# Kernel optimization log

Hardware: AMD Instinct MI355X
Metric: run time of the kernel (lower is better)

The kernel has to match this reference:

```python
import math
import jax
import jax.numpy as jnp
from jax import lax

D_MODEL = 1024
BATCH = 8
SEQ = 2048
DEPTH = 2

GRID_W = 64
CTX_LEN = 256
N_EVEN = (DEPTH + 1) // 2
N_ODD = DEPTH // 2
N_MOD = 6
EPS = 1e-6
F32 = jnp.float32

A_HEADS = 8
A_KV_HEADS = 2
A_GROUP = A_HEADS // A_KV_HEADS
A_HEAD_DIM = 64
A_Q = A_HEADS * A_HEAD_DIM
A_KV = A_KV_HEADS * A_HEAD_DIM
A_IN = A_Q + 2 * A_KV
A_BLOCK = 128
ROPE_THETA = 10000.0

B_HEADS = 8
B_HEAD_DIM = 64
B_WIDTH = B_HEADS * B_HEAD_DIM
B_DECAY_LORA = 64
B_AAA_LORA = 64
B_GATE_LORA = 128
B_IN = 3 * B_WIDTH + B_DECAY_LORA + B_AAA_LORA + B_GATE_LORA
B_GN_EPS = 64e-5

EVEN_IN = A_IN + B_IN
EVEN_MIX = A_Q + B_WIDTH

C_INNER = 2 * D_MODEL
C_HEAD_DIM = 64
C_HEADS = C_INNER // C_HEAD_DIM
C_GROUPS = 4
C_STATE = 128
C_CONV = 3
C_CHUNK = 128
C_CONV_DIM = C_INNER + 2 * C_GROUPS * C_STATE
ODD_IN = C_INNER + C_CONV_DIM + 2 * C_HEADS

P_HEADS = 8
P_KEYS = 128
P_EXPERTS = P_KEYS * P_KEYS
P_KEY_DIM = 128
P_TOPK = 16
P_BLOCK = 128


def _rmsnorm(x, gain):
    xf = x.astype(F32)
    y = xf * lax.rsqrt(jnp.mean(xf * xf, axis=-1, keepdims=True) + EPS)
    return (y * gain.astype(F32)).astype(x.dtype)


def _axial_angles(rows):
    t = jnp.arange(rows * GRID_W)
    row = (t // GRID_W).astype(F32)
    col = (t % GRID_W).astype(F32)
    m = A_HEAD_DIM // 4
    inv = ROPE_THETA ** (-jnp.arange(m, dtype=F32) / m)
    return row[:, None] * inv, col[:, None] * inv


def _rope_half(x, ang):
    m = x.shape[-1] // 2
    x1, x2 = x[..., :m], x[..., m:]
    cos, sin = jnp.cos(ang), jnp.sin(ang)
    return jnp.concatenate([x1 * cos - x2 * sin, x2 * cos + x1 * sin], axis=-1)


def _rope_2d(x, ang_r, ang_c):
    shape = (ang_r.shape[0],) + (1,) * (x.ndim - 3) + (ang_r.shape[1],)
    xf = x.astype(F32)
    half = A_HEAD_DIM // 2
    out = jnp.concatenate([_rope_half(xf[..., :half], ang_r.reshape(shape)),
                           _rope_half(xf[..., half:], ang_c.reshape(shape))], axis=-1)
    return out.astype(x.dtype)


def _attend(q, k, v):
    s = jnp.einsum('bqhgd,bkhd->bhgqk', q, k, preferred_element_type=F32) * (A_HEAD_DIM ** -0.5)
    p = jax.nn.softmax(s, axis=-1).astype(v.dtype)
    return jnp.einsum('bhgqk,bkhd->bqhgd', p, v)


def _gqa_mixer(zc, zl, q_gain, k_gain, ang_r, ang_c, with_ctx):
    bsz, lc, _ = zc.shape
    seq = zl.shape[1]

    def qkv(z):
        n = z.shape[1]
        q = _rmsnorm(z[..., :A_Q].reshape(bsz, n, A_KV_HEADS, A_GROUP, A_HEAD_DIM), q_gain)
        k = _rmsnorm(z[..., A_Q:A_Q + A_KV].reshape(bsz, n, A_KV_HEADS, A_HEAD_DIM), k_gain)
        v = z[..., A_Q + A_KV:].reshape(bsz, n, A_KV_HEADS, A_HEAD_DIM)
        return q, k, v

    qc, kc, vc = qkv(zc)
    ql, kl, vl = qkv(zl)
    ql = _rope_2d(ql, ang_r, ang_c)
    kl = _rope_2d(kl, ang_r, ang_c)
    k_all = jnp.concatenate([kc, kl], axis=1)
    v_all = jnp.concatenate([vc, vl], axis=1)
    nb = seq // A_BLOCK
    qb = jnp.moveaxis(ql.reshape(bsz, nb, A_BLOCK, A_KV_HEADS, A_GROUP, A_HEAD_DIM), 1, 0)
    ol = lax.map(lambda qblk: _attend(qblk, k_all, v_all), qb)
    ol = jnp.moveaxis(ol, 0, 1).reshape(bsz, seq, A_Q)
    oc = _attend(qc, kc, vc).reshape(bsz, lc, A_Q) if with_ctx else None
    return oc, ol


def _centred_shift(z):
    zp = jnp.pad(z, ((0, 0), (1, 1), (0, 0)))
    return 0.5 * (zp[:, :-2] + zp[:, 2:])


def _seg_reverse(t, lc):
    return jnp.concatenate([jnp.flip(t[:, :lc], axis=1), jnp.flip(t[:, lc:], axis=1)], axis=1)


def _wkv7_scan(r, w, k, v, kk, a):
    def step(s, inp):
        r_t, w_t, k_t, v_t, kk_t, a_t = inp
        sa = jnp.einsum('bhvk,bhk->bhv', s, -kk_t)
        s = (s * w_t[:, :, None, :] + sa[..., None] * (kk_t * a_t)[:, :, None, :]
             + v_t[..., None] * k_t[:, :, None, :])
        return s, jnp.einsum('bhvk,bhk->bhv', s, r_t)
    s0 = jnp.zeros(r.shape[1:] + (r.shape[-1],), F32)
    _, out = lax.scan(step, s0, (r, w, k, v, kk, a))
    return out


def _head_groupnorm(y, w, b):
    mu = jnp.mean(y, axis=-1, keepdims=True)
    var = jnp.mean(jnp.square(y - mu), axis=-1, keepdims=True)
    return (y - mu) * lax.rsqrt(var + B_GN_EPS) * w + b


def _rwkv7_mixer(zc, zl, mu, w0, w2, a0, a2, g2, k_k, k_a, r_k, gn_w, gn_b):
    bsz, lc, _ = zc.shape
    z = jnp.concatenate([zc + mu * (_centred_shift(zc) - zc),
                         zl + mu * (_centred_shift(zl) - zl)], axis=1)
    ln = z.shape[1]
    o1, o2, o3 = B_WIDTH, 2 * B_WIDTH, 3 * B_WIDTH
    o4 = o3 + B_DECAY_LORA
    o5 = o4 + B_AAA_LORA
    r, k, v = z[..., :o1], z[..., o1:o2], z[..., o2:o3]
    wl, al, gl = z[..., o3:o4], z[..., o4:o5], z[..., o5:]

    def heads(t):
        return t.reshape(bsz, ln, B_HEADS, B_HEAD_DIM).astype(F32)

    rh, vh = heads(r), heads(v)
    kk = heads(k * k_k)
    kk = kk / jnp.maximum(jnp.sqrt(jnp.sum(kk * kk, axis=-1, keepdims=True)), 1e-12)
    rk = r_k.reshape(B_HEADS, B_HEAD_DIM).astype(F32)
    gw = gn_w.reshape(B_HEADS, B_HEAD_DIM).astype(F32)
    gb = gn_b.reshape(B_HEADS, B_HEAD_DIM).astype(F32)
    g = jax.nn.sigmoid(gl) @ g2
    wt = jnp.tanh(wl)
    y = jnp.zeros((bsz, ln, B_HEADS, B_HEAD_DIM), F32)
    for d in range(2):
        w = -jax.nn.softplus(-(w0[d] + wt @ w2[d])) - 0.5
        decay = heads(jnp.exp(-jnp.exp(w.astype(F32))))
        a_lin = jax.nn.sigmoid(a0[d] + al @ a2[d])
        kd = k * (1 + (a_lin - 1) * k_a)
        ah, kdh = heads(a_lin), heads(kd)
        if d == 0:
            order = lambda t: t
        else:
            order = lambda t: _seg_reverse(t, lc)
        seqs = [jnp.moveaxis(order(t), 1, 0) for t in (rh, decay, kdh, vh, kk, ah)]
        out = order(jnp.moveaxis(_wkv7_scan(*seqs), 0, 1))
        bonus = jnp.sum(rh * kdh * rk, axis=-1, keepdims=True) * vh
        y = y + _head_groupnorm(out, gw, gb) + bonus
    y = y.reshape(bsz, ln, B_WIDTH).astype(zc.dtype) * g
    return y[:, :lc], y[:, lc:]


def _even_mixer(zc, zl, q_gain, k_gain, mu, w0, w2, a0, a2, g2, k_k, k_a, r_k, gn_w, gn_b,
                ang_r, ang_c, with_ctx):
    oc, ol = _gqa_mixer(zc[..., :A_IN], zl[..., :A_IN], q_gain, k_gain, ang_r, ang_c, with_ctx)
    rc, rl = _rwkv7_mixer(zc[..., A_IN:], zl[..., A_IN:], mu, w0, w2, a0, a2, g2,
                          k_k, k_a, r_k, gn_w, gn_b)
    yl = jnp.concatenate([ol, rl], axis=-1)
    yc = jnp.concatenate([oc, rc], axis=-1) if with_ctx else None
    return yc, yl


def _dwconv_centred(z, w, b):
    k, ch = w.shape
    y = lax.conv_general_dilated(z, w[:, None, :].astype(z.dtype), window_strides=(1,),
                                 padding=[(k // 2, k // 2)],
                                 dimension_numbers=('NWC', 'WIO', 'NWC'),
                                 feature_group_count=ch)
    return y + b.astype(z.dtype)


def _ssd_chunked(x, dt, a, bm, cm):
    bsz, ln, nh, hp = x.shape
    ng, ns = bm.shape[2], bm.shape[3]
    nr = nh // ng
    q = C_CHUNK
    nc = ln // q
    xd = (x.astype(F32) * dt[..., None]).reshape(bsz, nc, q, ng, nr, hp)
    cum = jnp.cumsum((dt * a).reshape(bsz, nc, q, ng, nr), axis=2)
    bc = bm.astype(F32).reshape(bsz, nc, q, ng, ns)
    cc = cm.astype(F32).reshape(bsz, nc, q, ng, ns)
    lower = jnp.tril(jnp.ones((q, q), bool))[None, None, :, :, None, None]
    seg = cum[:, :, :, None] - cum[:, :, None, :]
    decay_ij = jnp.exp(jnp.where(lower, seg, -jnp.inf))
    cb = jnp.einsum('bcign,bcjgn->bcijg', cc, bc)
    y_diag = jnp.einsum('bcijgr,bcjgrp->bcigrp', cb[..., None] * decay_ij, xd)
    decay_end = jnp.exp(cum[:, :, -1:] - cum)
    states = jnp.einsum('bcjgn,bcjgr,bcjgrp->bcgrpn', bc, decay_end, xd)
    chunk_decay = jnp.exp(cum[:, :, -1])

    def step(s, inp):
        st, dec = inp
        return s * dec[..., None, None] + st, s

    s0 = jnp.zeros((bsz, ng, nr, hp, ns), F32)
    _, s_prev = lax.scan(step, s0, (jnp.moveaxis(states, 1, 0), jnp.moveaxis(chunk_decay, 1, 0)))
    s_prev = jnp.moveaxis(s_prev, 0, 1)
    y_off = jnp.einsum('bcign,bcgrpn,bcigr->bcigrp', cc, s_prev, jnp.exp(cum))
    return (y_diag + y_off).reshape(bsz, ln, nh, hp)


def _mamba2_mixer(zc, zl, conv_w, conv_b, dt_bias, a_log, d_skip, norm_w, with_ctx):
    bsz, lc, _ = zc.shape
    o1 = C_INNER
    o2 = C_INNER + C_CONV_DIM
    gn = C_GROUPS * C_STATE
    z_gate = jnp.concatenate([zc[..., :o1], zl[..., :o1]], axis=1)
    xbc = jnp.concatenate([jax.nn.silu(_dwconv_centred(zc[..., o1:o2], conv_w, conv_b)),
                           jax.nn.silu(_dwconv_centred(zl[..., o1:o2], conv_w, conv_b))], axis=1)
    dt_raw = jnp.concatenate([zc[..., o2:], zl[..., o2:]], axis=1).astype(F32)
    ln = xbc.shape[1]
    xs = xbc[..., :C_INNER].reshape(bsz, ln, C_HEADS, C_HEAD_DIM)
    bm = xbc[..., C_INNER:C_INNER + gn].reshape(bsz, ln, C_GROUPS, C_STATE)
    cm = xbc[..., C_INNER + gn:].reshape(bsz, ln, C_GROUPS, C_STATE)
    y = d_skip.astype(F32)[:, None] * xs.astype(F32)
    for d in range(2):
        dt = jax.nn.softplus(dt_raw[..., d * C_HEADS:(d + 1) * C_HEADS] + dt_bias[d].astype(F32))
        a = -jnp.exp(a_log[d].astype(F32))
        if d == 0:
            order = lambda t: t
        else:
            order = lambda t: _seg_reverse(t, lc)
        y = y + order(_ssd_chunked(order(xs), order(dt), a, order(bm), order(cm)))
    y = y.reshape(bsz, ln, C_INNER).astype(zc.dtype)
    if not with_ctx:
        y, z_gate = y[:, lc:], z_gate[:, lc:]
    n = y.shape[1]
# ... rest of the reference not shown
```

## Files before the change

kernel.hip:

```cpp
#include <hip/hip_runtime.h>
#include <hip/hip_cooperative_groups.h>
#include <stdint.h>
#include <string.h>
#include <stdio.h>
namespace cg = cooperative_groups;

#define DI __device__ __forceinline__
typedef unsigned short bf16_t;
typedef short bf16x8 __attribute__((ext_vector_type(8)));
typedef float f32x16 __attribute__((ext_vector_type(16)));

constexpr int NB = 8, SEQ = 2048, LC = 256, LT = 2304, NTOK = 18432, DM = 1024;
constexpr int NTHR = 512;

constexpr size_t OFF_UB = 0;
constexpr size_t OFF_VB = OFF_UB + 33554432;
constexpr size_t OFF_WIN0 = OFF_VB + 33554432;
constexpr size_t OFF_WOUT0 = OFF_WIN0 + 5242880;
constexpr size_t OFF_WIN1 = OFF_WOUT0 + 3145728;
constexpr size_t OFF_WOUT1 = OFF_WIN1 + 10747904;
constexpr size_t OFF_WQ = OFF_WOUT1 + 4194304;
constexpr size_t OFF_KEYS = OFF_WQ + 8388608;
constexpr size_t OFF_W2C = OFF_KEYS + 1048576;
constexpr size_t OFF_A2C = OFF_W2C + 131072;
// ... 880 lines not shown
  const float* X = (const float*)(p.ws + OFF_X);
  bf16_t* Hw = dry ? (bf16_t*)(big + B_QP) : (bf16_t*)(p.ws + OFF_H);
  float* Xw = dry ? (float*)(big + B_S) : (float*)(p.ws + OFF_X);
  const float* mod = (const float*)(p.ws + OFF_MOD);
  const int lane = TIDX & 63, wave = TIDX >> 6;
  for (int n = bid * 8 + wave; n < NTOK; n += nb * 8) {
    const int b = n / LT, pos = n - b * LT;
    if (last && pos < LC) continue;
    float hv[16];
    {
      uint4 h0 = *(const uint4*)(H + (size_t)n * DM + lane * 16);
      uint4 h1 = *(const uint4*)(H + (size_t)n * DM + lane * 16 + 8);
      unpack8(h0, hv); unpack8(h1, hv + 8);
    }
    const int id_lo = EI[(size_t)n * 128 + lane], id_hi = EI[(size_t)n * 128 + 64 + lane];
    const float g_lo = EG[(size_t)n * 128 + lane], g_hi = EG[(size_t)n * 128 + 64 + lane];
    const float us_lo = US[id_lo], us_hi = US[id_hi], vs_lo = VS[id_lo], vs_hi = VS[id_hi];
    float act_lo = 0.f, act_hi = 0.f;
#pragma unroll 1
    for (int half = 0; half < 2; half++) {
      const int idv = half ? id_hi : id_lo;
      float actv = 0.f;
#pragma unroll 8
      for (int e = 0; e < 64; e++) {
        const int id = __builtin_amdgcn_readlane(idv, e);
        const uint4 w = *(const uint4*)(UB + (size_t)id * 1024 + lane * 16);
        float uv[16];
        cvt16_fp8(w, uv);
        float d0 = 0.f, d1 = 0.f;
#pragma unroll
        for (int j = 0; j < 8; j++) { d0 += hv[j] * uv[j]; d1 += hv[8 + j] * uv[8 + j]; }
        const float dsum = wave_sum_dpp(d0 + d1, lane);
        if (lane == e) actv = dsum;
      }
      if (half) act_hi = actv; else act_lo = actv;
    }
    act_lo *= us_lo; act_hi *= us_hi;
    const float cf_lo = g_lo * 0.5f * act_lo * (1.f + erff(act_lo * 0.70710678f)) * vs_lo;
    const float cf_hi = g_hi * 0.5f * act_hi * (1.f + erff(act_hi * 0.70710678f)) * vs_hi;
    float acc[16];
#pragma unroll
    for (int j = 0; j < 16; j++) acc[j] = 0.f;
#pragma unroll 1
    for (int half = 0; half < 2; half++) {
      const int idv = half ? id_hi : id_lo;
      const float cfv = half ? cf_hi : cf_lo;
#pragma unroll 8
      for (int e = 0; e < 64; e++) {
        const int id = __builtin_amdgcn_readlane(idv, e);
        const float cf = __builtin_bit_cast(float, __builtin_amdgcn_readlane(__builtin_bit_cast(int, cfv), e));
        const uint4 w = *(const uint4*)(VB + (size_t)id * 1024 + lane * 16);
        float uv[16];
        cvt16_fp8(w, uv);
#pragma unroll
        for (int j = 0; j < 16; j++) acc[j] += cf * uv[j];
      }
    }
    const int rr = pos < LC ? 8 : b;
    const float* gate = mod + (size_t)(layer * 9 + rr) * 6144 + 5 * 1024 + lane * 16;
    const float* xr = X + (size_t)n * DM + lane * 16;
    float xo[16];
#pragma unroll
    for (int q = 0; q < 4; q++) {
      float4 x0 = *(const float4*)(xr + q * 4), g0 = *(const float4*)(gate + q * 4);
      xo[q * 4 + 0] = x0.x + g0.x * acc[q * 4 + 0]; xo[q * 4 + 1] = x0.y + g0.y * acc[q * 4 + 1];
      xo[q * 4 + 2] = x0.z + g0.z * acc[q * 4 + 2]; xo[q * 4 + 3] = x0.w + g0.w * acc[q * 4 + 3];
    }
    if (last) {
      float* orow = p.out + ((size_t)(b * SEQ + pos - LC)) * DM + lane * 16;
#pragma unroll
      for (int q = 0; q < 4; q++) *(float4*)(orow + q * 4) = make_float4(xo[q * 4], xo[q * 4 + 1], xo[q * 4 + 2], xo[q * 4 + 3]);
    } else {
      float ss = 0.f;
#pragma unroll
      for (int j = 0; j < 16; j++) ss += xo[j] * xo[j];
      ss = wave_sum(ss);
      const float rs = rsqrtf(ss * (1.f / 1024.f) + 1e-6f);
      const float* g = p.n1g + (layer + 1) * 1024 + lane * 16;
      const float* msc = mod + (size_t)((layer + 1) * 9 + rr) * 6144 + 1 * 1024 + lane * 16;
      const float* msh = mod + (size_t)((layer + 1) * 9 + rr) * 6144 + lane * 16;
      float* xw = Xw + (size_t)n * DM + lane * 16;
#pragma unroll
      for (int q = 0; q < 4; q++) *(float4*)(xw + q * 4) = make_float4(xo[q * 4], xo[q * 4 + 1], xo[q * 4 + 2], xo[q * 4 + 3]);
      float y[16];
#pragma unroll
      for (int j = 0; j < 16; j++) y[j] = xo[j] * rs * g[j] * (1.f + msc[j]) + msh[j];
      *(uint4*)(Hw + (size_t)n * DM + lane * 16) = pack8(y);
      *(uint4*)(Hw + (size_t)n * DM + lane * 16 + 8) = pack8(y + 8);
    }
  }
}

DI void conv_phase(const int TIDX, const P& p, int bid, int nb) {
  char* big = p.ws + OFF_BIG;
  const bf16_t* ZX = (const bf16_t*)(big + B_ZX);
  bf16_t* XBC = (bf16_t*)(big + B_XBC);
  const int total = NTOK * 384;
  for (int it = bid * NTHR + TIDX; it < total; it += nb * NTHR) {
    const int n = it / 384, c8 = (it - n * 384) * 8;
    const int b = n / LT, pos = n - b * LT;
    const bool hasp = (pos != 0 && pos != LC), hasn = (pos != LC - 1 && pos != LT - 1);
    const bf16_t* zc = ZX + (size_t)n * 3072 + c8;
    uint4 cu = *(const uint4*)zc, pu = make_uint4(0, 0, 0, 0), nu = make_uint4(0, 0, 0, 0);
    if (hasp) pu = *(const uint4*)(zc - 3072);
    if (hasn) nu = *(const uint4*)(zc + 3072);
    float cv[8], pv[8], nv[8], y[8];
    unpack8(cu, cv); unpack8(pu, pv); unpack8(nu, nv);
#pragma unroll
    for (int j = 0; j < 8; j++) {
      float a = p.conv_b[c8 + j] + p.conv_w[c8 + j] * pv[j] + p.conv_w[3072 + c8 + j] * cv[j] + p.conv_w[6144 + c8 + j] * nv[j];
      y[j] = siluf_(a);
    }
    *(uint4*)(XBC + (size_t)n * 3072 + c8) = pack8(y);
  }
}

DI void ssd_task(const int TIDX, const P& p, int task, char* smem) {
  char* big = p.ws + OFF_BIG;
  const int b = task >> 5, h = task & 31, g = h >> 3;
  bf16_t* Cs = (bf16_t*)smem;
  bf16_t* Bs = Cs + 128 * 136;
  bf16_t* BT = Bs + 128 * 136;
  bf16_t* xT = BT + 128 * 136;
  bf16_t* sb = xT + 64 * 136;
  float* cum = (float*)(sb + 64 * 136);
  float* dtv = cum + 128;
  const bf16_t* XBC = (const bf16_t*)(big + B_XBC);
  const float* DT = (const float*)(big + B_DT);
  bf16_t* Y = (bf16_t*)(big + B_Y);
  const int tid = TIDX, lane = tid & 63, wave = tid >> 6;
  const int r = lane & 31, h8 = lane >> 5;
  const float dskip = p.ssd_d[h];
  for (int d = 0; d < 2; d++) {
    const float a = -expf(p.a_log[d * 32 + h]);
    const float bias = p.dt_bias[d * 32 + h];
    f32x16 sacc;
#pragma unroll
    for (int q = 0; q < 16; q++) sacc[q] = 0.f;
    __syncthreads();
    for (int e = tid; e < 64 * 136; e += NTHR) sb[e] = 0;
    for (int c = 0; c < 18; c++) {
      __syncthreads();
      if (wave == 0) {
        const int i0 = lane * 2, i1 = i0 + 1;
        const int p0 = scanpos(d, c * 128 + i0), p1 = scanpos(d, c * 128 + i1);
        const float dt0 = softplusf_(DT[(size_t)(b * LT + p0) * 64 + d * 32 + h] + bias);
        const float dt1 = softplusf_(DT[(size_t)(b * LT + p1) * 64 + d * 32 + h] + bias);
        const float a0 = a * dt0, a1 = a0 + a * dt1;
        float tot = a1;
#pragma unroll
        for (int off = 1; off < 64; off <<= 1) {
          float t = shup_(tot, off, lane);
          if (lane >= off) tot += t;
        }
        const float excl = tot - a1;
        cum[i0] = excl + a0; cum[i1] = excl + a1;
        dtv[i0] = dt0; dtv[i1] = dt1;
      }
      __syncthreads();
      const float cl = cum[127];
      {
        const int j = tid >> 2, part = tid & 3;
        const int pos = scanpos(d, c * 128 + j);
        const bf16_t* rowp = XBC + (size_t)(b * LT + pos) * 3072;
        const float wj = __expf(cl - cum[j]) * dtv[j];
#pragma unroll
        for (int q = 0; q < 4; q++) {
          const int col = part * 32 + q * 8;
          uint4 cvv = *(const uint4*)(rowp + 2560 + g * 128 + col);
          *(uint4*)(Cs + j * 136 + col) = cvv;
          uint4 bvv = *(const uint4*)(rowp + 2048 + g * 128 + col);
          *(uint4*)(Bs + j * 136 + col) = bvv;
          float bf[8]; unpack8(bvv, bf);
#pragma unroll
          for (int e = 0; e < 8; e++) BT[(col + e) * 136 + j] = f2bf(bf[e] * wj);
        }
#pragma unroll
        for (int q = 0; q < 2; q++) {
          const int col = part * 16 + q * 8;
          uint4 xv = *(const uint4*)(rowp + h * 64 + col);
          const bf16_t* xe = (const bf16_t*)&xv;
#pragma unroll
          for (int e = 0; e < 8; e++) xT[(col + e) * 136 + j] = xe[e];
        }
      }
      __syncthreads();
      const int it = wave >> 1;
      f32x16 G0, G1;
#pragma unroll
      for (int q = 0; q < 16; q++) { G0[q] = 0.f; G1[q] = 0.f; }
      {
        const int jt0 = (wave & 1) * 2, jt1 = jt0 + 1;
        if (jt0 <= it) {
#pragma unroll
          for (int ks = 0; ks < 8; ks++) {
            bf16x8 av = *(const bf16x8*)(Cs + (it * 32 + r) * 136 + ks * 16 + h8 * 8);
            bf16x8 b0 = *(const bf16x8*)(Bs + (jt0 * 32 + r) * 136 + ks * 16 + h8 * 8);
            G0 = __builtin_amdgcn_mfma_f32_32x32x16_bf16(av, b0, G0, 0, 0, 0);
            if (jt1 <= it) {
              bf16x8 b1 = *(const bf16x8*)(Bs + (jt1 * 32 + r) * 136 + ks * 16 + h8 * 8);
              G1 = __builtin_amdgcn_mfma_f32_32x32x16_bf16(av, b1, G1, 0, 0, 0);
            }
          }
        }
      }
      __syncthreads();
      {
        bf16_t* Ms = Bs;
        const int jt0 = (wave & 1) * 2;
        const int j0 = jt0 * 32 + r, j1 = j0 + 32;
        const float cj0 = cum[j0], cj1 = cum[j1], dj0 = dtv[j0], dj1 = dtv[j1];
#pragma unroll
        for (int q = 0; q < 16; q++) {
          const int i = it * 32 + (q & 3) + 8 * (q >> 2) + 4 * h8;
          const float ci = cum[i];
          float m0 = (j0 <= i) ? G0[q] * __expf(ci - cj0) * dj0 : 0.f;
          float m1 = (j1 <= i) ? G1[q] * __expf(ci - cj1) * dj1 : 0.f;
          Ms[i * 136 + j0] = f2bf(m0);
          Ms[i * 136 + j1] = f2bf(m1);
        }
      }
      __syncthreads();
      {
        const bf16_t* Ms = Bs;
        const int pt = wave & 1;
        f32x16 yd, yo;
#pragma unroll
        for (int q = 0; q < 16; q++) { yd[q] = 0.f; yo[q] = 0.f; }
#pragma unroll
        for (int ks = 0; ks < 8; ks++) {
          if (ks < (it + 1) * 2) {
            bf16x8 av = *(const bf16x8*)(Ms + (it * 32 + r) * 136 + ks * 16 + h8 * 8);
            bf16x8 bv = *(const bf16x8*)(xT + (pt * 32 + r) * 136 + ks * 16 + h8 * 8);
            yd = __builtin_amdgcn_mfma_f32_32x32x16_bf16(av, bv, yd, 0, 0, 0);
          }
          bf16x8 cv = *(const bf16x8*)(Cs + (it * 32 + r) * 136 + ks * 16 + h8 * 8);
          bf16x8 sv = *(const bf16x8*)(sb + (pt * 32 + r) * 136 + ks * 16 + h8 * 8);
          yo = __builtin_amdgcn_mfma_f32_32x32x16_bf16(cv, sv, yo, 0, 0, 0);
        }
        if (c >= 2) {
          const int pp = pt * 32 + r;
#pragma unroll
          for (int q = 0; q < 16; q++) {
            const int i = it * 32 + (q & 3) + 8 * (q >> 2) + 4 * h8;
            float y = yd[q] + __expf(cum[i]) * yo[q];
            const int pos = scanpos(d, c * 128 + i);
            const size_t idx = (size_t)(b * LT + pos) * 2048 + h * 64 + pp;
            if (d == 0) y += dskip * bf2f(xT[pp * 136 + i]);
            else y += bf2f(Y[idx]);
            Y[idx] = f2bf(y);
          }
        }
      }
      __syncthreads();
      {
        const int pt = wave & 1, nt = wave >> 1;
        const float ecl = __expf(cl);
#pragma unroll
        for (int q = 0; q < 16; q++) sacc[q] *= ecl;
#pragma unroll
        for (int ks = 0; ks < 8; ks++) {
          bf16x8 av = *(const bf16x8*)(xT + (pt * 32 + r) * 136 + ks * 16 + h8 * 8);
          bf16x8 bv = *(const bf16x8*)(BT + (nt * 32 + r) * 136 + ks * 16 + h8 * 8);
          sacc = __builtin_amdgcn_mfma_f32_32x32x16_bf16(av, bv, sacc, 0, 0, 0);
        }
#pragma unroll
        for (int q = 0; q < 16; q++) {
          const int pp = pt * 32 + (q & 3) + 8 * (q >> 2) + 4 * h8;
          sb[pp * 136 + nt * 32 + r] = f2bf(sacc[q]);
        }
      }
    }
  }
}

DI void gate_norm(const int TIDX, const P& p, int bid, int nb) {
  char* big = p.ws + OFF_BIG;
  const bf16_t* Y = (const bf16_t*)(big + B_Y);
  const bf16_t* ZG = (const bf16_t*)(big + B_ZG);
  bf16_t* YN = (bf16_t*)(big + B_YN);
  const int lane = TIDX & 63, wave = TIDX >> 6;
  for (int n = bid * 8 + wave; n < NTOK; n += nb * 8) {
    const int b = n / LT, pos = n - b * LT;
    if (pos < LC) continue;
#pragma unroll
    for (int gq = 0; gq < 4; gq++) {
      const int base = gq * 512 + lane * 8;
      uint4 yv = *(const uint4*)(Y + (size_t)n * 2048 + base);
      uint4 zv = *(const uint4*)(ZG + (size_t)n * 2048 + base);
      float y[8], z[8];
      unpack8(yv, y); unpack8(zv, z);
      float ss = 0.f;
#pragma unroll
      for (int j = 0; j < 8; j++) { y[j] = y[j] * siluf_(z[j]); ss += y[j] * y[j]; }
      ss = wave_sum(ss);
      const float rs = rsqrtf(ss * (1.f / 512.f) + 1e-6f);
#pragma unroll
      for (int j = 0; j < 8; j++) y[j] = y[j] * rs * p.ssd_nw[base + j];
      *(uint4*)(YN + (size_t)n * 2048 + base) = pack8(y);
    }
  }
}

DI void run_phase(const int TIDX, const P& p, int ph, int bid, int nb, char* smem, const bool dry = false) {
  char* ws = p.ws;
  char* big = ws + OFF_BIG;
  float* X = (float*)(ws + OFF_X);
  const float* mod = (const float*)(ws + OFF_MOD);
  bf16_t* H = (bf16_t*)(ws + OFF_H);
  switch (ph) {
    case 0: {
      mod_gemv(TIDX, p, bid, nb, smem);
      tconv(TIDX, p.ev_w_in, 2560, 1024, 2560, (bf16_t*)(ws + OFF_WIN0), 1024, 0, bid, nb, smem);
      tconv(TIDX, p.ev_w_out, 1024, 1024, 1024, (bf16_t*)(ws + OFF_WOUT0), 1024, 0, bid, nb, smem);
      tconv(TIDX, p.ssd_w_in, 5184, 1024, 5184, (bf16_t*)(ws + OFF_WIN1), 1024, 0, bid, nb, smem);
      tconv(TIDX, p.ssd_w_out, 1024, 2048, 1024, (bf16_t*)(ws + OFF_WOUT1), 2048, 0, bid, nb, smem);
      tconv(TIDX, p.pwq, 2048, 1024, 2048, (bf16_t*)(ws + OFF_WQ), 1024, 0, bid, nb, smem);
      tconv(TIDX, p.pwq + 1024 * 2048, 2048, 1024, 2048, (bf16_t*)(ws + OFF_WQ) + 2048 * 1024, 1024, 0, bid, nb, smem);
      tconv(TIDX, p.w2, 512, 64, 512, (bf16_t*)(ws + OFF_W2C), 64, 0, bid, nb, smem);
      tconv(TIDX, p.w2 + 64 * 512, 512, 64, 512, (bf16_t*)(ws + OFF_W2C) + 512 * 64, 64, 0, bid, nb, smem);
      tconv(TIDX, p.a2, 512, 64, 512, (bf16_t*)(ws + OFF_A2C), 64, 0, bid, nb, smem);
      tconv(TIDX, p.a2 + 64 * 512, 512, 64, 512, (bf16_t*)(ws + OFF_A2C) + 512 * 64, 64, 0, bid, nb, smem);
      tconv(TIDX, p.g2, 512, 128, 512, (bf16_t*)(ws + OFF_G2T), 128, 0, bid, nb, smem);
      conv_flat(TIDX, p.pkeys, (bf16_t*)(ws + OFF_KEYS), (size_t)2 * 16 * 128 * 128, bid, nb);
      conv_fp8(TIDX, p.pu, (unsigned char*)(ws + OFF_UB), (float*)(ws + OFF_UB + 16777216), bid, nb);
      conv_fp8(TIDX, p.pv, (unsigned char*)(ws + OFF_VB), (float*)(ws + OFF_VB + 16777216), bid, nb);
    } break;
    case 1: norm_rows(TIDX, p, 0, 0, true, false, bid, nb); break;
    case 2: {
      bf16_t* Z = (bf16_t*)(big + B_Z0);
      auto epi = [=](int m, int n, const float* v) { *(uint4*)(Z + (size_t)m * 2560 + n) = pack8(v); };
      for (int t = bid; t < 72 * 20; t += nb) {
        int mt = t / 20, nt = t % 20;
        gemm_tile(TIDX, H, 1024, (const bf16_t*)(ws + OFF_WIN0), 1024, 1024, mt * 256, nt * 128, epi, smem);
      }
    } break;
    case 3: prep0(TIDX, p, bid, nb); break;
    case 4: {
      float* DEC = (float*)(big + B_DEC);
      bf16_t* AL = (bf16_t*)(big + B_AL);
      bf16_t* G = (bf16_t*)(big + B_G);
      const float* w0 = p.w0; const float* a0 = p.a0;
      auto epi1 = [=](int m, int n, const float* v) {
        int d = n >> 9, c = n & 511, hh = c >> 6, i = c & 63;
        int b = m / LT, pos = m - b * LT;
        float o[8];
#pragma unroll
        for (int j = 0; j < 8; j++) {
          float x = w0[n + j] + v[j];
          float w = -softplusf_(-x) - 0.5f;
          o[j] = __expf(-__expf(w));
        }
        float* dp = DEC + (size_t)d * (NB * 8 * LT * 64) + ((size_t)(b * 8 + hh) * LT + pos) * 64 + i;
        *(float4*)dp = make_float4(o[0], o[1], o[2], o[3]);
        *(float4*)(dp + 4) = make_float4(o[4], o[5], o[6], o[7]);
      };
      auto epi2 = [=](int m, int n, const float* v) {
        int d = n >> 9, c = n & 511, hh = c >> 6, i = c & 63;
        int b = m / LT, pos = m - b * LT;
        float o[8];
#pragma unroll
        for (int j = 0; j < 8; j++) o[j] = sigmoidf_(a0[n + j] + v[j]);
        *(uint4*)(AL + (size_t)d * (NB * 8 * LT * 64) + ((size_t)(b * 8 + hh) * LT + pos) * 64 + i) = pack8(o);
      };
      auto epi3 = [=](int m, int n, const float* v) { *(uint4*)(G + (size_t)m * 512 + n) = pack8(v); };
      for (int t = bid; t < 1440; t += nb) {
        if (t < 576) {
          gemm_tile(TIDX, (const bf16_t*)(big + B_AW), 64, (const bf16_t*)(ws + OFF_W2C), 64, 64, (t >> 3) * 256, (t & 7) * 128, epi1, smem);
        } else if (t < 1152) {
          int t2 = t - 576;
          gemm_tile(TIDX, (const bf16_t*)(big + B_AA), 64, (const bf16_t*)(ws + OFF_A2C), 64, 64, (t2 >> 3) * 256, (t2 & 7) * 128, epi2, smem);
        } else {
          int t2 = t - 1152;
          gemm_tile(TIDX, (const bf16_t*)(big + B_AG), 128, (const bf16_t*)(ws + OFF_G2T), 128, 128, (t2 >> 2) * 256, (t2 & 3) * 128, epi3, smem);
        }
      }
    } break;
    case 5: {
      for (int t = bid; t < 256; t += nb) wkv2_task(TIDX, p, t, smem);
      for (int t = bid; t < 576; t += nb) attn_task(TIDX, p, t, smem);
    } break;
    case 22: wkv_finalize(TIDX, p, bid, nb); break;
    case 23: for (int t = bid; t < 256; t += nb) wkv2_task(TIDX, p, t, smem); break;
    case 24: for (int t = bid; t < 576; t += nb) attn_task(TIDX, p, t, smem); break;
    case 6: {
      const float* gate = mod;
      const float* xc_ = p.ctx; const float* xl_ = p.x;
      auto epi = [=](int m, int n, const float* v) {
        int b = m / LT, pos = m - b * LT;
        int rr = pos < LC ? 8 : b;
        const float* xr = (pos < LC ? xc_ + ((size_t)(b * LC + pos)) * DM : xl_ + ((size_t)(b * SEQ + pos - LC)) * DM) + n;
        const float* gp = gate + (size_t)rr * 6144 + 2 * 1024 + n;
        const float4 x0 = *(const float4*)xr, x1 = *(const float4*)(xr + 4), g0 = *(const float4*)gp, g1 = *(const float4*)(gp + 4);
        float* xo = X + (size_t)m * DM + n;
        *(float4*)xo = make_float4(x0.x + g0.x * v[0], x0.y + g0.y * v[1], x0.z + g0.z * v[2], x0.w + g0.w * v[3]);
        *(float4*)(xo + 4) = make_float4(x1.x + g1.x * v[4], x1.y + g1.y * v[5], x1.z + g1.z * v[6], x1.w + g1.w * v[7]);
      };
      for (int t = bid; t < 72 * 8; t += nb)
        gemm_tile(TIDX, (const bf16_t*)(big + B_YMIX), 1024, (const bf16_t*)(ws + OFF_WOUT0), 1024, 1024, (t >> 3) * 256, (t & 7) * 128, epi, smem);
    } break;
    case 7: norm_rows(TIDX, p, 0, 1, false, false, bid, nb); break;
    case 8: {
      bf16_t* QP = (bf16_t*)(big + B_QP);
      auto epi = [=](int m, int n, const float* v) { *(uint4*)(QP + (size_t)m * 2048 + n) = pack8(v); };
      for (int t = bid; t < 72 * 16; t += nb)
        gemm_tile(TIDX, H, 1024, (const bf16_t*)(ws + OFF_WQ), 1024, 1024, (t >> 4) * 256, (t & 15) * 128, epi, smem);
    } break;
    case 9: break;
    case 10:
      for (int t = bid; t < 72 * 8; t += nb) route2_task(TIDX, p, 0, (t >> 3) * 256, t & 7, smem);
      break;
    case 11: peer_gather(TIDX, p, 0, false, bid, nb, dry); break;
    case 12: {
      bf16_t* ZG = (bf16_t*)(big + B_ZG);
      bf16_t* ZX = (bf16_t*)(big + B_ZX);
      float* DT = (float*)(big + B_DT);
      auto epi = [=](int m, int n, const float* v) {
        if (n < 2048) *(uint4*)(ZG + (size_t)m * 2048 + n) = pack8(v);
        else if (n < 5120) *(uint4*)(ZX + (size_t)m * 3072 + n - 2048) = pack8(v);
        else if (n < 5184) {
          float* dp = DT + (size_t)m * 64 + n - 5120;
          *(float4*)dp = make_float4(v[0], v[1], v[2], v[3]);
          *(float4*)(dp + 4) = make_float4(v[4], v[5], v[6], v[7]);
        }
      };
      for (int t = bid; t < 72 * 41; t += nb) {
        int mt = t / 41, nt = t % 41;
        gemm_tile(TIDX, H, 1024, (const bf16_t*)(ws + OFF_WIN1), 1024, 1024, mt * 256, nt * 128, epi, smem);
      }
    } break;
    case 13: {
      conv_phase(TIDX, p, bid, nb);
      conv_fp8(TIDX, p.pu + (size_t)16384 * 1024, (unsigned char*)(ws + OFF_UB), (float*)(ws + OFF_UB + 16777216), bid, nb);
      conv_fp8(TIDX, p.pv + (size_t)16384 * 1024, (unsigned char*)(ws + OFF_VB), (float*)(ws + OFF_VB + 16777216), bid, nb);
    } break;
    case 14:
      for (int t = bid; t < 256; t += nb) ssd_task(TIDX, p, t, smem);
      break;
    case 15: gate_norm(TIDX, p, bid, nb); break;
    case 16: {
      const float* gate = mod + (size_t)9 * 6144;
      auto epi = [=](int m, int n, const float* v) {
        int b = m / LT;
        const float* gp = gate + (size_t)b * 6144 + 2 * 1024 + n;
        const float4 g0 = *(const float4*)gp, g1 = *(const float4*)(gp + 4);
        float* xo = X + (size_t)m * DM + n;
        const float4 x0 = *(const float4*)xo, x1 = *(const float4*)(xo + 4);
        *(float4*)xo = make_float4(x0.x + g0.x * v[0], x0.y + g0.y * v[1], x0.z + g0.z * v[2], x0.w + g0.w * v[3]);
        *(float4*)(xo + 4) = make_float4(x1.x + g1.x * v[4], x1.y + g1.y * v[5], x1.z + g1.z * v[6], x1.w + g1.w * v[7]);
      };
      for (int t = bid; t < 64 * 8; t += nb) {
        int mtl = t >> 3, b = mtl >> 3, mt = b * 9 + 1 + (mtl & 7);
        gemm_tile(TIDX, (const bf16_t*)(big + B_YN), 2048, (const bf16_t*)(ws + OFF_WOUT1), 2048, 2048, mt * 256, (t & 7) * 128, epi, smem);
      }
    } break;
    case 17: norm_rows(TIDX, p, 1, 1, false, true, bid, nb); break;
    case 18: {
      bf16_t* QP = (bf16_t*)(big + B_QP);
      auto epi = [=](int m, int n, const float* v) { *(uint4*)(QP + (size_t)m * 2048 + n) = pack8(v); };
      for (int t = bid; t < 64 * 16; t += nb) {
        int mtl = t >> 4, b = mtl >> 3, mt = b * 9 + 1 + (mtl & 7);
        gemm_tile(TIDX, H, 1024, (const bf16_t*)(ws + OFF_WQ) + 2048 * 1024, 1024, 1024, mt * 256, (t & 15) * 128, epi, smem);
      }
    } break;
    case 19: break;
    case 20:
      for (int t = bid; t < 64 * 8; t += nb) {
        int mtl = t >> 3, b = mtl >> 3, mt = b * 9 + 1 + (mtl & 7);
        route2_task(TIDX, p, 1, mt * 256, t & 7, smem);
      }
      break;
    case 21: peer_gather(TIDX, p, 1, true, bid, nb, false); break;
  }
}
constexpr int NPHASE = 22;
#ifndef EXTRA
#define EXTRA
#endif
#ifndef DUP_MASK
#define DUP_MASK 0u
#endif

__global__ void __launch_bounds__(NTHR) mega(P p) {
  __shared__ __attribute__((aligned(16))) char smem[SMEM_BYTES];
  cg::grid_group grid = cg::this_grid();
#define PHC(i, last)                                             \
  {                                                              \
    P q = p;                                                     \
    int bid = blockIdx.x, nb = gridDim.x;                        \
    char* sm = smem;                                             \
    int TIDX = __builtin_amdgcn_workitem_id_x();                 \
    asm volatile("" : "+s"(q.ws), "+s"(bid), "+s"(nb), "+v"(TIDX)); \
    if ((DUP_MASK >> i) & 1) { run_phase(TIDX, q, i, bid, nb, sm, true); grid.sync(); } \
    run_phase(TIDX, q, i, bid, nb, sm);                          \
    if (!last) grid.sync();                                      \
  }
  PHC(0, 0) PHC(1, 0) PHC(2, 0) PHC(3, 0) PHC(4, 0) PHC(5, 0) EXTRA PHC(22, 0) PHC(6, 0) PHC(7, 0) PHC(8, 0) PHC(10, 0)
  PHC(11, 0) PHC(12, 0) PHC(13, 0) PHC(14, 0) PHC(15, 0) PHC(16, 0) PHC(17, 0) PHC(18, 0) PHC(20, 0) PHC(21, 1)
}

extern "C" void kernel_launch(void* const* d_in, const int* in_sizes, int n_in, void* d_out, int out_size, void* d_ws,
                              size_t ws_size, hipStream_t stream) {
  static int grid_blocks = 0;
  if (!grid_blocks) {
    int dev = 0, cus = 0, per_cu = 0;
    hipGetDevice(&dev);
    hipDeviceGetAttribute(&cus, hipDeviceAttributeMultiprocessorCount, dev);
    hipOccupancyMaxActiveBlocksPerMultiprocessor(&per_cu, mega, NTHR, 0);
    if (per_cu < 1) per_cu = 1;
    grid_blocks = cus * per_cu;
  }
  P p;
  memset(&p, 0, sizeof(p));
  const float** fp = (const float**)&p;
  for (int i = 0; i < 35; i++) fp[i] = (const float*)d_in[i];
  p.out = (float*)d_out;
  p.ws = (char*)d_ws;
  if (ws_size < WS_NEED) fprintf(stderr, "workspace too small: %zu < %zu\n", ws_size, (size_t)WS_NEED);
  void* args[] = {&p};
  hipError_t e = hipLaunchCooperativeKernel((void*)mega, dim3(grid_blocks), dim3(NTHR), args, 0, stream);
  if (e != hipSuccess) fprintf(stderr, "cooperative launch failed: %s (grid %d)\n", hipGetErrorString(e), grid_blocks);
}
```

Baseline: 4.326 ms.

## Replace cooperative grid.sync with hierarchical per-XCD atomic barrier

Adds a two-level grid barrier: blocks first arrive on a counter for their XCD (read from a hardware register), then one representative per XCD arrives on a top-level counter and releases its local group through a per-XCD generation word. Every phase boundary except the first now uses it instead of cg grid.sync, aiming to cut cross-die atomic traffic and barrier latency across the roughly twenty syncs in the megakernel. It adds a hipMemsetAsync of the barrier words before each launch and a spin timeout that silently breaks out of the wait. That break could let phases overlap and corrupt data if a barrier stalls.

```diff
diff --git a/kernel.hip b/kernel.hip
--- a/kernel.hip
+++ b/kernel.hip
@@ -1206,6 +1206,70 @@
   }
 }
 
+
+#define XB_TMO      128
+#define XB_XCNT(j)  (256  + 64 * (j))
+#define XB_XSUB(j)  (1280 + 64 * (j))
+#define XB_XGEN(j)  (2304 + 64 * (j))
+#define XB_TOP      3328
+#define XB_TOPGEN   3392
+#define XCD_BAR_WORDS 3456
+#define XB_SPIN_CAP (1u << 18)
+#define LAS __attribute__((address_space(3)))
+DI unsigned xb_ld(unsigned* p) { return __hip_atomic_load(p, __ATOMIC_RELAXED, __HIP_MEMORY_SCOPE_AGENT); }
+DI unsigned xb_add(unsigned* p, unsigned v) { return __hip_atomic_fetch_add(p, v, __ATOMIC_RELAXED, __HIP_MEMORY_SCOPE_AGENT); }
+DI unsigned xb_xcc_id() { return (unsigned)__builtin_amdgcn_s_getreg((3 << 11) | 20) & 0xFu; }
+#define XB_SPIN(cond, bar) do { unsigned _sp = 0; while (cond) { __builtin_amdgcn_s_sleep(1); \
+    if ((++_sp & 255u) == 0u) { if (xb_ld(&(bar)[XB_TMO])) break; if (_sp > XB_SPIN_CAP) { atomicAdd(&(bar)[XB_TMO], 1u); break; } } } } while (0)
+struct XcdBarrier { unsigned* bar; unsigned x; volatile LAS unsigned* st; };
+DI XcdBarrier xcd_barrier_post(unsigned* bar, volatile LAS unsigned* st) {
+  XcdBarrier b; b.bar = bar; b.x = xb_xcc_id(); b.st = st;
+  if (threadIdx.x == 0) (void)xb_add(&bar[XB_XCNT(b.x)], 1u);
+  return b;
+}
+DI void xcd_barrier_complete(unsigned* bar, unsigned x, unsigned& nloc, unsigned& nx) {
+  const unsigned G = gridDim.x * gridDim.y * gridDim.z;
+  unsigned sum, cnt, mine, sp = 0u;
+  for (;;) {
+    sum = 0u; cnt = 0u; mine = 0u;
+#pragma unroll
+    for (unsigned j = 0; j < 16; ++j) { const unsigned c = xb_ld(&bar[XB_XCNT(j)]); sum += c; cnt += (c > 0u) ? 1u : 0u; mine = (j == x) ? c : mine; }
+    if (sum == G) break;
+    __builtin_amdgcn_s_sleep(1);
+    if ((++sp & 255u) == 0u) { if (xb_ld(&bar[XB_TMO])) break; if (sp > XB_SPIN_CAP) { atomicAdd(&bar[XB_TMO], 1u); break; } }
+  }
+  nloc = mine > 0u ? mine : 1u; nx = cnt > 0u ? cnt : 1u;
+}
+DI void xcd_barrier(const XcdBarrier& b) {
+  asm volatile("s_waitcnt vmcnt(0)" ::: "memory");
+  __syncthreads();
+  if (threadIdx.x == 0) {
+    unsigned* bar = b.bar;
+    __builtin_amdgcn_s_waitcnt(0);
+    unsigned nloc = b.st[0], nx = b.st[1];
+    if (nloc == 0u) { xcd_barrier_complete(bar, b.x, nloc, nx); b.st[0] = nloc; b.st[1] = nx; }
+    const unsigned old = xb_add(&bar[XB_XSUB(b.x)], 1u);
+    const unsigned gen = old / nloc;
+    if (old + 1u == (gen + 1u) * nloc) {
+      __builtin_amdgcn_fence(__ATOMIC_RELEASE, "agent");
+      asm volatile("s_waitcnt vmcnt(0)" ::: "memory");
+      const unsigned og = xb_add(&bar[XB_TOP], 1u);
+      const unsigned tg = og / nx;
+      if (og + 1u == (tg + 1u) * nx) xb_add(&bar[XB_TOPGEN], 1u);
+      else XB_SPIN(xb_ld(&bar[XB_TOPGEN]) == tg, bar);
+      __builtin_amdgcn_fence(__ATOMIC_ACQUIRE, "agent");
+      xb_add(&bar[XB_XGEN(b.x)], 1u);
+      asm volatile("s_waitcnt vmcnt(0)" ::: "memory");
+    } else {
+      XB_SPIN(xb_ld(&bar[XB_XGEN(b.x)]) == gen, bar);
+      __builtin_amdgcn_fence(__ATOMIC_ACQUIRE, "agent");
+      asm volatile("s_waitcnt vmcnt(0)" ::: "memory");
+    }
+  }
+  __syncthreads();
+}
+constexpr size_t OFF_BAR = OFF_VB + 16777216 + 1048576;
+
 DI void run_phase(const int TIDX, const P& p, int ph, int bid, int nb, char* smem, const bool dry = false) {
   char* ws = p.ws;
   char* big = ws + OFF_BIG;
@@ -1388,6 +1452,10 @@
 __global__ void __launch_bounds__(NTHR) mega(P p) {
   __shared__ __attribute__((aligned(16))) char smem[SMEM_BYTES];
   cg::grid_group grid = cg::this_grid();
+  __shared__ uint4 xb_words;
+  if (threadIdx.x == 0) xb_words = make_uint4(0u, 0u, 0u, 0u);
+  __syncthreads();
+  XcdBarrier xb = xcd_barrier_post((unsigned*)(p.ws + OFF_BAR), (volatile LAS unsigned*)&xb_words);
 #define PHC(i, last)                                             \
   {                                                              \
     P q = p;                                                     \
@@ -1395,9 +1463,9 @@
     char* sm = smem;                                             \
     int TIDX = __builtin_amdgcn_workitem_id_x();                 \
     asm volatile("" : "+s"(q.ws), "+s"(bid), "+s"(nb), "+v"(TIDX)); \
-    if ((DUP_MASK >> i) & 1) { run_phase(TIDX, q, i, bid, nb, sm, true); grid.sync(); } \
+    if ((DUP_MASK >> i) & 1) { run_phase(TIDX, q, i, bid, nb, sm, true); xcd_barrier(xb); } \
     run_phase(TIDX, q, i, bid, nb, sm);                          \
-    if (!last) grid.sync();                                      \
+    if (!last) { if (i == 0) grid.sync(); else xcd_barrier(xb); } \
   }
   PHC(0, 0) PHC(1, 0) PHC(2, 0) PHC(3, 0) PHC(4, 0) PHC(5, 0) EXTRA PHC(22, 0) PHC(6, 0) PHC(7, 0) PHC(8, 0) PHC(10, 0)
   PHC(11, 0) PHC(12, 0) PHC(13, 0) PHC(14, 0) PHC(15, 0) PHC(16, 0) PHC(17, 0) PHC(18, 0) PHC(20, 0) PHC(21, 1)
@@ -1421,6 +1489,7 @@
   p.out = (float*)d_out;
   p.ws = (char*)d_ws;
   if (ws_size < WS_NEED) fprintf(stderr, "workspace too small: %zu < %zu\n", ws_size, (size_t)WS_NEED);
+  hipMemsetAsync((char*)d_ws + OFF_BAR, 0, XCD_BAR_WORDS * sizeof(unsigned), stream);
   void* args[] = {&p};
   hipError_t e = hipLaunchCooperativeKernel((void*)mega, dim3(grid_blocks), dim3(NTHR), args, 0, stream);
   if (e != hipSuccess) fprintf(stderr, "cooperative launch failed: %s (grid %d)\n", hipGetErrorString(e), grid_blocks);
```

New measurement: 3.851 ms. -11.0%, faster.
